# Performance work log

Hardware: AMD Instinct MI355X
Metric: run time of the kernel (lower is better)

The kernel has to match this reference:

```python
"""Hybrid streaming-encoder trunk: interleaved token mixers with DeepNorm post-LN.

Layer i uses token mixer (i mod 2):
  0 -> multi-scale trailing-window pooling mixer (PoolFormer style, 4 channel groups, windows 2/4/8/16)
  1 -> stick-breaking attention (no softmax, no positional encoding, strictly causal)
Every layer is followed by a dense SwiGLU channel mixer.
Residual update per sublayer: x <- LayerNorm(alpha * x + sublayer(x)), alpha = (2*DEPTH)^(1/4).

Inputs:  x (BATCH, SEQ, D_MODEL) float32 plus per-layer parameters.
Output:  (BATCH, SEQ, D_MODEL).
"""
import math
import jax, jax.numpy as jnp
from jax import lax


D_MODEL = 1024
BATCH = 8
SEQ = 4096
DEPTH = 2

N_MIXERS = 2
N_POOL_LAYERS = (DEPTH + N_MIXERS - 1) // N_MIXERS
N_SB_LAYERS = DEPTH // N_MIXERS

POOL_WINDOWS = (2, 4, 8, 16)
N_POOL_GROUPS = len(POOL_WINDOWS)
POOL_GROUP_W = D_MODEL // N_POOL_GROUPS

N_HEADS = 16
HEAD_DIM = D_MODEL // N_HEADS
Q_BLOCK = 128

D_FF = ((8 * D_MODEL // 3 + 255) // 256) * 256

DEEPNORM_ALPHA = (2.0 * DEPTH) ** 0.25
DEEPNORM_BETA = (8.0 * DEPTH) ** -0.25
LN_EPS = 1e-5


def _layer_norm(x, g, b):
    xf = x.astype(jnp.float32)
    mu = jnp.mean(xf, axis=-1, keepdims=True)
    var = jnp.mean(jnp.square(xf - mu), axis=-1, keepdims=True)
    y = (xf - mu) * lax.rsqrt(var + LN_EPS) * g.astype(jnp.float32) + b.astype(jnp.float32)
    return y.astype(x.dtype)


def _pool_mixer(x, w_grp, scale):
    """x: (B,S,D); w_grp: (G,C,C); scale: (D,). Trailing-window mean minus token, per-group linear, channel scale."""
    B, S, D = x.shape
    xg = x.reshape(B, S, N_POOL_GROUPS, POOL_GROUP_W)
    xf = xg.astype(jnp.float32)
    c = jnp.cumsum(xf, axis=1)
    c = jnp.concatenate([jnp.zeros((B, 1, N_POOL_GROUPS, POOL_GROUP_W), jnp.float32), c], axis=1)
    t = jnp.arange(S)
    pooled = []
    for g, w in enumerate(POOL_WINDOWS):
        cg = c[:, :, g]
        hi = cg[:, 1:]
        lo = jnp.pad(cg, ((0, 0), (w - 1, 0), (0, 0)))[:, :S]
        cnt = jnp.minimum(t + 1, w).astype(jnp.float32)[None, :, None]
        pooled.append((hi - lo) / cnt)
    pooled = jnp.stack(pooled, axis=2)
    mix = (pooled - xf).astype(x.dtype)
    y = jnp.einsum('bsgc,gcd->bsgd', mix, w_grp).reshape(B, S, D)
    return y * scale


def _stick_breaking_attention(x, w_qkv, w_o):
    """x: (B,S,D). Strictly causal stick-breaking attention swept in 128-query blocks."""
    B, S, D = x.shape
    qkv = jnp.einsum('bsd,de->bse', x, w_qkv).reshape(B, S, 3, N_HEADS, HEAD_DIM)
    q = jnp.transpose(qkv[:, :, 0], (0, 2, 1, 3))
    k = jnp.transpose(qkv[:, :, 1], (0, 2, 1, 3))
    v = jnp.transpose(qkv[:, :, 2], (0, 2, 1, 3))
    inv_sqrt_d = 1.0 / math.sqrt(HEAD_DIM)
    outs = []
    for blk in range(S // Q_BLOCK):
        q0 = blk * Q_BLOCK
        q1 = q0 + Q_BLOCK
        qb = q[:, :, q0:q1]
        kb = k[:, :, :q1]
        vb = v[:, :, :q1]
        z = jnp.einsum('bhqd,bhkd->bhqk', qb, kb).astype(jnp.float32) * inv_sqrt_d
        qpos = (q0 + jnp.arange(Q_BLOCK))[:, None]
        kpos = jnp.arange(q1)[None, :]
        mask = kpos < qpos
        log_beta = jax.nn.log_sigmoid(z)
        log_1mb = jnp.where(mask, jax.nn.log_sigmoid(-z), 0.0)
        suffix = lax.cumsum(log_1mb, axis=3, reverse=True) - log_1mb
        a = jnp.where(mask, jnp.exp(log_beta + suffix), 0.0)
        outs.append(jnp.einsum('bhqk,bhkd->bhqd', a.astype(vb.dtype), vb))
    o = jnp.concatenate(outs, axis=2)
    o = jnp.transpose(o, (0, 2, 1, 3)).reshape(B, S, D)
    return jnp.einsum('bsd,de->bse', o, w_o)


def _swiglu(x, w_gate, w_up, w_down):
    h = jax.nn.silu(jnp.einsum('bsd,df->bsf', x, w_gate)) * jnp.einsum('bsd,df->bsf', x, w_up)
    return jnp.einsum('bsf,fd->bsd', h, w_down)


def setup_inputs(seed: int = 0) -> dict:
    key = jax.random.key(seed)
    ks = jax.random.split(key, 16)
    f32 = jnp.float32
    D, F, C = D_MODEL, D_FF, POOL_GROUP_W
    x = jax.random.normal(ks[0], (BATCH, SEQ, D), f32)
    ln_mix_g = 1.0 + 0.02 * jax.random.normal(ks[1], (DEPTH, D), f32)
    ln_mix_b = 0.02 * jax.random.normal(ks[2], (DEPTH, D), f32)
    ln_ffn_g = 1.0 + 0.02 * jax.random.normal(ks[3], (DEPTH, D), f32)
    ln_ffn_b = 0.02 * jax.random.normal(ks[4], (DEPTH, D), f32)
    pool_w = jax.random.normal(ks[5], (N_POOL_LAYERS, N_POOL_GROUPS, C, C), f32) * (C ** -0.5) * DEEPNORM_BETA
    pool_scale = 1.0 + 0.02 * jax.random.normal(ks[6], (N_POOL_LAYERS, D), f32)
    w_qk = jax.random.normal(ks[7], (N_SB_LAYERS, D, 2 * D), f32) * (D ** -0.5)
    w_v = jax.random.normal(ks[8], (N_SB_LAYERS, D, D), f32) * (D ** -0.5) * DEEPNORM_BETA
    w_qkv = jnp.concatenate([w_qk, w_v], axis=-1)
    w_o = jax.random.normal(ks[9], (N_SB_LAYERS, D, D), f32) * (D ** -0.5) * DEEPNORM_BETA
    w_gate = jax.random.normal(ks[10], (DEPTH, D, F), f32) * (D ** -0.5)
    w_up = jax.random.normal(ks[11], (DEPTH, D, F), f32) * (D ** -0.5) * DEEPNORM_BETA
    w_down = jax.random.normal(ks[12], (DEPTH, F, D), f32) * (F ** -0.5) * DEEPNORM_BETA
    return {"x": x, "ln_mix_g": ln_mix_g, "ln_mix_b": ln_mix_b, "ln_ffn_g": ln_ffn_g, "ln_ffn_b": ln_ffn_b,
            "pool_w": pool_w, "pool_scale": pool_scale, "w_qkv": w_qkv, "w_o": w_o,
            "w_gate": w_gate, "w_up": w_up, "w_down": w_down}


def reference(x, ln_mix_g, ln_mix_b, ln_ffn_g, ln_ffn_b, pool_w, pool_scale, w_qkv, w_o, w_gate, w_up, w_down):
    for i in range(DEPTH):
        j = i // N_MIXERS
        if i % N_MIXERS == 0:
            m = _pool_mixer(x, pool_w[j], pool_scale[j])
        else:
            m = _stick_breaking_attention(x, w_qkv[j], w_o[j])
        x = _layer_norm(DEEPNORM_ALPHA * x + m, ln_mix_g[i], ln_mix_b[i])
        f = _swiglu(x, w_gate[i], w_up[i], w_down[i])
        x = _layer_norm(DEEPNORM_ALPHA * x + f, ln_ffn_g[i], ln_ffn_b[i])
    return x
```

## Files before the change

kernel.hip:

```cpp
#include <hip/hip_runtime.h>
#include <hip/hip_cooperative_groups.h>
#include <cstdio>
#include <cstdint>
namespace cg = cooperative_groups;

#define LAS __attribute__((address_space(3)))
typedef unsigned short bf16_t;
typedef short bf16x8 __attribute__((ext_vector_type(8)));
typedef float f32x4 __attribute__((ext_vector_type(4)));
typedef float f32x2 __attribute__((ext_vector_type(2)));
typedef float f32x16 __attribute__((ext_vector_type(16)));
typedef unsigned u32x4 __attribute__((ext_vector_type(4)));
typedef unsigned u32x2 __attribute__((ext_vector_type(2)));
typedef short v4i16_t __attribute__((ext_vector_type(4)));

constexpr int SEQ = 4096, NB = 8, M = NB * SEQ, D = 1024, FF = 2816, NGU = 2 * FF, NQKV = 3 * D, NH = 16;
constexpr float ALPHA = 1.41421356237309515f;
constexpr float LN_EPS = 1e-5f;
constexpr float QSCALE = 0.125f * 1.4426950408889634f;

constexpr size_t MiB = 1u << 20;
constexpr size_t WS_BAR = 0;
constexpr size_t WS_VEC = 1 * MiB;
constexpr size_t WS_ST = 2 * MiB;
constexpr size_t WS_WPOOL = 8 * MiB, WS_WQKV = 9 * MiB, WS_WO = 15 * MiB, WS_WGU0 = 17 * MiB, WS_WGU1 = 28 * MiB, WS_WD0 = 39 * MiB, WS_WD1 = 45 * MiB;
constexpr size_t WS_XB = 64 * MiB;
constexpr size_t WS_R = 128 * MiB;
constexpr size_t WS_H = WS_R, WS_Q = WS_R, WS_K = WS_R + 64 * MiB, WS_V = WS_R + 128 * MiB, WS_O = WS_R + 192 * MiB, WS_MIX = WS_R + 192 * MiB;
constexpr size_t WS_END = WS_R + 256 * MiB;
constexpr int V_CS_QKV = 0, V_BW_QKV = 3072, V_CS_GU0 = 6144, V_BW_GU0 = V_CS_GU0 + NGU, V_CS_GU1 = V_BW_GU0 + NGU, V_BW_GU1 = V_CS_GU1 + NGU;
constexpr int VEC_TOT = V_BW_GU1 + NGU;
constexpr size_t WS_VPART = 6 * MiB;

constexpr int RING_BYTES = 131072, EPI_OFF = RING_BYTES, EPI_BYTES = 8192, MISC_OFF = EPI_OFF + EPI_BYTES, LDS_BYTES = MISC_OFF + 256;

__device__ __forceinline__ unsigned f2bf(float f) { unsigned u = __builtin_bit_cast(unsigned, f); return (u + 0x7fffu + ((u >> 16) & 1u)) >> 16; }
__device__ __forceinline__ unsigned pk2(float lo, float hi) { return f2bf(lo) | (f2bf(hi) << 16); }
__device__ __forceinline__ float bfround(float f) { return __builtin_bit_cast(float, f2bf(f) << 16); }
__device__ __forceinline__ unsigned cvt_pk_bf16(float lo, float hi) { unsigned r; asm volatile("v_cvt_pk_bf16_f32 %0, %1, %2" : "=v"(r) : "v"(lo), "v"(hi)); return r; }

namespace pg8 {
constexpr int BM = 256, BK = 64, HALF = 128, HTB = HALF * BK * 2, STAGE_BYTES = 8 * HTB, NXCD = 8, WGM = 8;
__host__ __device__ __forceinline__ int lds_byte(int r, int c) { const int st = (r >> 4) * 2 + (c >> 5), rr = r & 15, cc = c & 31, ob = rr * 64 + cc * 2; return st * 1024 + (ob ^ (((ob >> 9) & 1) << 5)); }
__host__ __device__ __forceinline__ void stage_rc(int b, int& R, int& C) { const int st = b / 1024, sb = b % 1024, swz = sb ^ (((sb >> 9) & 1) << 5); R = (st >> 1) * 16 + swz / 64; C = (st & 1) * 32 + (swz % 64) / 2; }
__host__ __device__ __forceinline__ int perm32(int rho) { const int n = rho >> 4, i = rho & 15; return 8 * (i >> 2) + 4 * n + (i & 3); }

struct Unit { int pm, pn; };
struct Gemm { const bf16_t* A; const bf16_t* Bt; int M, N, K, lda, ldb, acol; };

struct StaticOrder {
    int nM, nN, nwg, G, c;
    __device__ void init(int M_, int N_, int G_, int c_) { nM = M_ / BM; nN = N_ / BM; nwg = nM * nN; G = G_; c = c_; }
    __device__ bool next(int i, Unit& u) const {
        const long L = (long)i * G + c; if (L >= nwg) return false;
        int wgid = (int)L; { const int q = nwg / NXCD, r = nwg % NXCD, xcd = wgid % NXCD, off = wgid / NXCD; wgid = (xcd < r ? xcd * (q + 1) : r * (q + 1) + (xcd - r) * q) + off; }
        const int nig = WGM * nN, gid = wgid / nig, fm = gid * WGM, gsz = (nM - fm) < WGM ? (nM - fm) : WGM;
        u.pm = fm + ((wgid % nig) % gsz); u.pn = (wgid % nig) / gsz; return true;
    }
};

__device__ __forceinline__ void row_stats(const float* st, size_t row, float& mu, float& rstd) {
    const f32x4* p = (const f32x4*)(st + row * 8);
    const f32x4 a = p[0], b = p[1];
    const float mean = ((a.x + a.z) + (b.x + b.z)) * 0.25f;
    const float d0 = a.x - mean, d1 = a.z - mean, d2 = b.x - mean, d3 = b.z - mean;
    const float m2 = (a.y + a.w) + (b.y + b.w) + 256.0f * ((d0 * d0 + d1 * d1) + (d2 * d2 + d3 * d3));
    mu = mean; rstd = 1.0f / sqrtf(m2 * (1.0f / 1024.0f) + LN_EPS);
}


struct EpiSwiglu {
    static constexpr bool PERM = true;
    bf16_t* Hout; const float* st; const float* cs; const float* bw;
    __device__ __forceinline__ void operator()(f32x4 (&acc)[2][2][4][2], const Unit& u, int wr, int wc, int fr, int fq, LAS unsigned char*, int, int) const {
        const int tc = u.pn * BM + wc * 32 + 8 * fq, hc = u.pn * HALF + wc * 32 + 8 * fq;
        f32x4 csv[2][2], bwv[2][2];
#pragma unroll
        for (int bj = 0; bj < 2; ++bj)
#pragma unroll
            for (int n = 0; n < 2; ++n) { csv[bj][n] = *(const f32x4*)(cs + tc + bj * HALF + 4 * n); bwv[bj][n] = *(const f32x4*)(bw + tc + bj * HALF + 4 * n); }
#pragma unroll
        for (int ai = 0; ai < 2; ++ai)
#pragma unroll
            for (int m = 0; m < 4; ++m) {
                const size_t row = (size_t)u.pm * BM + ai * HALF + wr * 64 + m * 16 + fr;
                float mu, rs; row_stats(st, row, mu, rs);
                unsigned w[4];
#pragma unroll
                for (int n = 0; n < 2; ++n) {
                    const f32x4 g = (acc[ai][0][m][n] - mu * csv[0][n]) * rs + bwv[0][n];
                    const f32x4 up = (acc[ai][1][m][n] - mu * csv[1][n]) * rs + bwv[1][n];
                    float h[4];
#pragma unroll
                    for (int e = 0; e < 4; ++e) { const float ex = __builtin_amdgcn_exp2f(g[e] * -1.4426950408889634f); h[e] = g[e] * __builtin_amdgcn_rcpf(1.0f + ex) * up[e]; }
                    w[2 * n] = cvt_pk_bf16(h[0], h[1]); w[2 * n + 1] = cvt_pk_bf16(h[2], h[3]);
                }
                *(u32x4*)(Hout + row * FF + hc) = (u32x4){w[0], w[1], w[2], w[3]};
                if (m & 1) asm volatile("" ::: "memory");
            }
    }
};
struct EpiQkv {
    static constexpr bool PERM = true;
    bf16_t* O; size_t stride; const float* st; const float* cs; const float* bw;
    __device__ __forceinline__ void operator()(f32x4 (&acc)[2][2][4][2], const Unit& u, int wr, int wc, int fr, int fq, LAS unsigned char*, int, int) const {
        const int tc = u.pn * BM + wc * 32 + 8 * fq; const int t = u.pn >> 2; const int oc = (u.pn & 3) * BM + wc * 32 + 8 * fq;
        bf16_t* base = O + (size_t)t * stride; const float sc = (t == 0) ? QSCALE : 1.0f;
        f32x4 csv[2][2], bwv[2][2];
#pragma unroll
        for (int bj = 0; bj < 2; ++bj)
#pragma unroll
            for (int n = 0; n < 2; ++n) { csv[bj][n] = *(const f32x4*)(cs + tc + bj * HALF + 4 * n); bwv[bj][n] = *(const f32x4*)(bw + tc + bj * HALF + 4 * n); }
#pragma unroll
        for (int ai = 0; ai < 2; ++ai)
#pragma unroll
            for (int m = 0; m < 4; ++m) {
                const size_t row = (size_t)u.pm * BM + ai * HALF + wr * 64 + m * 16 + fr;
                float mu, rs; row_stats(st, row, mu, rs);
#pragma unroll
                for (int bj = 0; bj < 2; ++bj) {
                    const f32x4 v0 = ((acc[ai][bj][m][0] - mu * csv[bj][0]) * rs + bwv[bj][0]) * sc;
                    const f32x4 v1 = ((acc[ai][bj][m][1] - mu * csv[bj][1]) * rs + bwv[bj][1]) * sc;
                    *(u32x4*)(base + row * D + oc + bj * HALF) = (u32x4){cvt_pk_bf16(v0[0], v0[1]), cvt_pk_bf16(v0[2], v0[3]), cvt_pk_bf16(v1[0], v1[1]), cvt_pk_bf16(v1[2], v1[3])};
                }
                if (m & 1) asm volatile("" ::: "memory");
            }
    }
};
template <int MODE> struct EpiRes {
    static constexpr bool PERM = false;
    const float* base; float* y; bf16_t* yb; const float* stp; float* sto; const float* v0; const float* v1;
    __device__ __forceinline__ void operator()(f32x4 (&acc)[2][2][4][2], const Unit& u, int wr, int wc, int fr, int fq, LAS unsigned char* el, int wid, int lane) const {
        LAS f32x2* P = (LAS f32x2*)el;
        const int col0 = u.pn * BM + wc * 32 + 4 * fq;
        f32x4 ga[2][2], gb[2][2];
#pragma unroll
        for (int bj = 0; bj < 2; ++bj)
#pragma unroll
            for (int n = 0; n < 2; ++n) { const int c = col0 + bj * HALF + n * 16; ga[bj][n] = *(const f32x4*)(v0 + c); if (MODE == 1) gb[bj][n] = *(const f32x4*)(v1 + c) * ALPHA; else gb[bj][n] = (f32x4){0.f, 0.f, 0.f, 0.f}; }
#pragma unroll
        for (int ai = 0; ai < 2; ++ai)
#pragma unroll
            for (int m = 0; m < 4; ++m) {
                const int rl = ai * HALF + wr * 64 + m * 16 + fr; const size_t row = (size_t)u.pm * BM + rl; const size_t off = row * D + col0;
                float mu = 0.f, rs = 0.f; if (MODE == 1) { row_stats(stp, row, mu, rs); rs *= ALPHA; }
                float s = 0.f;
#pragma unroll
                for (int bj = 0; bj < 2; ++bj)
#pragma unroll
                    for (int n = 0; n < 2; ++n) {
                        const f32x4 bs = *(const f32x4*)(base + off + bj * HALF + n * 16); f32x4 v;
                        if (MODE == 0) v = bs * ALPHA + acc[ai][bj][m][n] * ga[bj][n];
                        else v = (bs - mu) * rs * ga[bj][n] + gb[bj][n] + acc[ai][bj][m][n];
                        acc[ai][bj][m][n] = v; s += (v[0] + v[1]) + (v[2] + v[3]);
                        *(f32x4*)(y + off + bj * HALF + n * 16) = v;
                        if (yb) *(u32x2*)(yb + off + bj * HALF + n * 16) = (u32x2){cvt_pk_bf16(v[0], v[1]), cvt_pk_bf16(v[2], v[3])};
                    }
                s += __shfl_xor(s, 16); s += __shfl_xor(s, 32);
                const float mw = s * (1.0f / 64.0f); float q = 0.f;
#pragma unroll
                for (int bj = 0; bj < 2; ++bj)
#pragma unroll
                    for (int n = 0; n < 2; ++n) { const f32x4 d = acc[ai][bj][m][n] - mw; q += (d[0] * d[0] + d[1] * d[1]) + (d[2] * d[2] + d[3] * d[3]); }
                q += __shfl_xor(q, 16); q += __shfl_xor(q, 32);
                if (fq == 0) P[rl * 4 + wc] = (f32x2){mw, q};
                asm volatile("" ::: "memory");
            }
        asm volatile("s_waitcnt lgkmcnt(0)" ::: "memory"); __builtin_amdgcn_s_barrier(); asm volatile("" ::: "memory");
        if (lane < 32) {
            const int row = wid * 32 + lane;
            const f32x2 a = P[row * 4 + 0], b = P[row * 4 + 1], c = P[row * 4 + 2], d = P[row * 4 + 3];
            const float mt = ((a.x + b.x) + (c.x + d.x)) * 0.25f;
            const float da = a.x - mt, db = b.x - mt, dc = c.x - mt, dd = d.x - mt;
            const float m2 = (a.y + b.y) + (c.y + d.y) + 64.0f * ((da * da + db * db) + (dc * dc + dd * dd));
            *(f32x2*)(sto + ((size_t)u.pm * BM + row) * 8 + u.pn * 2) = (f32x2){mt, m2};
        }
        asm volatile("s_waitcnt lgkmcnt(0)" ::: "memory"); __builtin_amdgcn_s_barrier(); asm volatile("" ::: "memory");
    }
};

template <class Epi, class Sched>
__device__ __forceinline__ void gemm_phase(LAS unsigned char* lds, LAS unsigned char* el, const Gemm g, const Sched& S, const Epi& E) {
    int tid = threadIdx.x; asm volatile("" : "+v"(tid));
    const int wid = __builtin_amdgcn_readfirstlane(tid >> 6), lane = tid & 63, wr = wid >> 2, wc = wid & 3, fr = lane & 15, fq = lane >> 4;
    int K = g.K; asm volatile("" : "+s"(K));
    const int nt = K / BK;
    unsigned voffA[2], voffB[2];
#pragma unroll
    for (int i = 0; i < 2; ++i) { int R, C; stage_rc(tid * 16 + i * 8192, R, C); const int Rb = Epi::PERM ? ((R & ~31) + perm32(R & 31)) : R;
        voffA[i] = (unsigned)(R * g.lda + C) * 2u; voffB[i] = (unsigned)(Rb * g.ldb + C) * 2u; }
    const size_t kstep = (size_t)(BK * 2);
    const size_t hstepA = (size_t)HALF * g.lda * 2, hstepB = (size_t)HALF * g.ldb * 2, tstepA = 2 * hstepA, tstepB = 2 * hstepB, cstepA = (size_t)g.acol * 2;
    const unsigned ldsw = (unsigned)wid * 1024u;
    const int aoff = lds_byte(wr * 64 + fr, fq * 8), boff = lds_byte(wc * 32 + fr, fq * 8);
#define PG8_SA(b, h) (((b) * 2 + (h)) * HTB)
#define PG8_SB(b, h) ((4 + (b) * 2 + (h)) * HTB)
#define PG8_STAGE(bufoff, gbase, voff) do { _Pragma("unroll") for (int _i = 0; _i < 2; ++_i) \
        __builtin_amdgcn_global_load_lds((const unsigned*)((const char*)(gbase) + (voff)[_i]), (LAS unsigned*)(lds + (bufoff) + ldsw + _i * 8192), 16, 0, 0); } while (0)
#define PG8_LDA(dst, b, h) do { _Pragma("unroll") for (int m = 0; m < 4; ++m) _Pragma("unroll") for (int k = 0; k < 2; ++k) dst[m][k] = *(const LAS bf16x8*)(lds + PG8_SA(b, h) + aoff + m * 2048 + k * 1024); } while (0)
#define PG8_LDB(dst, b, h) do { _Pragma("unroll") for (int n = 0; n < 2; ++n) _Pragma("unroll") for (int k = 0; k < 2; ++k) dst[n][k] = *(const LAS bf16x8*)(lds + PG8_SB(b, h) + boff + n * 2048 + k * 1024); } while (0)
#define PG8_MMA(ai, bj, At, Bt) do { __builtin_amdgcn_s_setprio(1); _Pragma("unroll") for (int m = 0; m < 4; ++m) _Pragma("unroll") for (int n = 0; n < 2; ++n) _Pragma("unroll") for (int k = 0; k < 2; ++k) \
        acc[ai][bj][m][n] = __builtin_amdgcn_mfma_f32_16x16x32_bf16(Bt[n][k], At[m][k], acc[ai][bj][m][n], 0, 0, 0); __builtin_amdgcn_s_setprio(0); } while (0)
#define PG8_WAIT_V(n) asm volatile("s_waitcnt vmcnt(" #n ")" ::: "memory")
#define PG8_WAIT_L(n) asm volatile("s_waitcnt lgkmcnt(" #n ")" ::: "memory")
#define PG8_BAR __builtin_amdgcn_s_barrier()
#define PG8_SCHED __builtin_amdgcn_sched_barrier(0)
    Unit cur, nxt; int ui = 0;
    if (!S.next(0, cur)) return;
    f32x4 acc[2][2][4][2];
#pragma unroll
    for (int a = 0; a < 2; ++a)
#pragma unroll
        for (int b = 0; b < 2; ++b)
#pragma unroll
            for (int m = 0; m < 4; ++m)
#pragma unroll
                for (int n = 0; n < 2; ++n) acc[a][b][m][n] = (f32x4){0.f, 0.f, 0.f, 0.f};
    bf16x8 At[4][2], B0[2][2], B1[2][2];
    const char* cA = (const char*)g.A + (size_t)cur.pm * tstepA + (size_t)cur.pn * cstepA; const char* cB = (const char*)g.Bt + (size_t)cur.pn * tstepB;
    PG8_STAGE(PG8_SB(0, 0), cB, voffB); PG8_STAGE(PG8_SB(0, 1), cB + hstepB, voffB); PG8_STAGE(PG8_SA(0, 0), cA, voffA); PG8_STAGE(PG8_SA(0, 1), cA + hstepA, voffA);
    if (wr == 1) PG8_BAR;
    PG8_WAIT_V(2); PG8_BAR;
    PG8_STAGE(PG8_SB(1, 0), cB + kstep, voffB); PG8_STAGE(PG8_SA(1, 0), cA + kstep, voffA); PG8_STAGE(PG8_SB(1, 1), cB + hstepB + kstep, voffB);
    PG8_WAIT_V(6); PG8_BAR;
    for (;;) {
        const bool has_next = S.next(ui + 1, nxt);
        const char* nA = has_next ? (const char*)g.A + (size_t)nxt.pm * tstepA + (size_t)nxt.pn * cstepA : cA; const char* nB = has_next ? (const char*)g.Bt + (size_t)nxt.pn * tstepB : cB;
        for (int t = 0; t < nt; t += 2) {
            const bool last = (t == nt - 2);
            const char* a1 = cA + (size_t)(t + 1) * kstep;
            const char* a2 = last ? nA : cA + (size_t)(t + 2) * kstep; const char* b2 = last ? nB : cB + (size_t)(t + 2) * kstep;
            const char* a3 = a2 + kstep; const char* b3 = b2 + kstep;
            PG8_LDB(B0, 0, 0); PG8_LDB(B1, 0, 1); PG8_SCHED; PG8_LDA(At, 0, 0); PG8_STAGE(PG8_SA(1, 1), a1 + hstepA, voffA);
            PG8_WAIT_V(8); PG8_WAIT_L(0); PG8_BAR; PG8_MMA(0, 0, At, B0); PG8_MMA(0, 1, At, B1); PG8_BAR; PG8_SCHED;
            PG8_LDA(At, 0, 1); PG8_STAGE(PG8_SB(0, 0), b2, voffB); PG8_STAGE(PG8_SB(0, 1), b2 + hstepB, voffB); PG8_STAGE(PG8_SA(0, 0), a2, voffA);
            PG8_WAIT_V(8); PG8_WAIT_L(0); PG8_BAR; PG8_MMA(1, 0, At, B0); PG8_MMA(1, 1, At, B1); PG8_BAR; PG8_SCHED;
            PG8_LDB(B0, 1, 0); PG8_LDB(B1, 1, 1); PG8_SCHED; PG8_LDA(At, 1, 0); PG8_STAGE(PG8_SA(0, 1), a2 + hstepA, voffA);
            PG8_WAIT_V(8); PG8_WAIT_L(0); PG8_BAR; PG8_MMA(0, 0, At, B0); PG8_MMA(0, 1, At, B1); PG8_BAR; PG8_SCHED;
            PG8_LDA(At, 1, 1); PG8_STAGE(PG8_SB(1, 0), b3, voffB); PG8_STAGE(PG8_SB(1, 1), b3 + hstepB, voffB); PG8_STAGE(PG8_SA(1, 0), a3, voffA);
            PG8_WAIT_V(8); PG8_WAIT_L(0); PG8_BAR; PG8_MMA(1, 0, At, B0); PG8_MMA(1, 1, At, B1); PG8_BAR; PG8_SCHED;
        }
        if (wr == 0) PG8_BAR;
        { Unit eu = cur; int efr = fr, efq = fq, elane = lane;
          asm volatile("" : "+s"(eu.pm), "+s"(eu.pn), "+v"(efr), "+v"(efq), "+v"(elane));
          E(acc, eu, wr, wc, efr, efq, el, wid, elane); }
        if (!has_next) break;
#pragma unroll
        for (int a = 0; a < 2; ++a)
#pragma unroll
            for (int b = 0; b < 2; ++b)
#pragma unroll
                for (int m = 0; m < 4; ++m)
#pragma unroll
                    for (int n = 0; n < 2; ++n) acc[a][b][m][n] = (f32x4){0.f, 0.f, 0.f, 0.f};
        cur = nxt; cA = nA; cB = nB; ++ui;
        if (wr == 1) PG8_BAR;
    }
    PG8_WAIT_V(0);
    PG8_BAR;
#undef PG8_SA
#undef PG8_SB
#undef PG8_STAGE
#undef PG8_LDA
#undef PG8_LDB
#undef PG8_MMA
#undef PG8_WAIT_V
#undef PG8_WAIT_L
#undef PG8_BAR
#undef PG8_SCHED
}
}

__device__ __forceinline__ int crow(int r, int hi) { return (r & 3) + 8 * (r >> 2) + 4 * hi; }
__device__ __forceinline__ void attn_phase(LAS unsigned char* lds, const bf16_t* Q, const bf16_t* Kp, const bf16_t* Vp, bf16_t* O, int blk, int G) {
    int tid = threadIdx.x; asm volatile("" : "+v"(tid));
    const int lane = tid & 63, r32 = lane & 31, hi = lane >> 5;
    const int wid = __builtin_amdgcn_readfirstlane(tid >> 6);
    LAS unsigned char* vbuf = lds + wid * 8192;
    LAS bf16_t* obuf = (LAS bf16_t*)(vbuf + 4096);
    LAS unsigned char* vrd = vbuf + ((lane >> 4) & 1) * 32 + (lane & 3) * 8 + (4 * hi + ((lane & 15) >> 2)) * 64;
    LAS bf16x8* vw = (LAS bf16x8*)(vbuf + (lane & 1) * 2048 + (lane >> 1) * 64);
    for (int u = blk; u < (NB * NH * SEQ) / 256; u += G) {
        const int bh = u >> 4, qblk = ((u & 15) << 3) + wid;
        const int b = bh >> 4, h = bh & 15;
        const size_t rowb = (size_t)b * SEQ;
        const bf16_t* qp = Q + (rowb + (size_t)qblk * 32 + r32) * D + h * 64 + hi * 32;
        bf16x8 qf[4];
#pragma unroll
        for (int d0 = 0; d0 < 4; ++d0) qf[d0] = *(const bf16x8*)(qp + d0 * 8);
        const bf16_t* kp = Kp + (rowb + r32) * D + h * 64 + hi * 32;
        const bf16_t* vp = Vp + (rowb + (lane >> 1)) * D + h * 64 + (lane & 1) * 32;
        bf16x8 kf[4], vr[4];
#pragma unroll
        for (int d0 = 0; d0 < 4; ++d0) { kf[d0] = *(const bf16x8*)(kp + (size_t)qblk * 32 * D + d0 * 8); vr[d0] = *(const bf16x8*)(vp + (size_t)qblk * 32 * D + d0 * 8); }
        f32x16 o0, o1;
#pragma unroll
        for (int r = 0; r < 16; ++r) { o0[r] = 0.f; o1[r] = 0.f; }
        float carry = 1.0f;
        for (int kt = qblk; kt >= 0; --kt) {
#pragma unroll
            for (int c = 0; c < 4; ++c) vw[c] = vr[c];
            f32x16 s;
#pragma unroll
            for (int r = 0; r < 16; ++r) s[r] = 0.f;
#pragma unroll
            for (int d0 = 0; d0 < 4; ++d0) s = __builtin_amdgcn_mfma_f32_32x32x16_bf16(kf[d0], qf[d0], s, 0, 0, 0);
            if (kt > 0) {
#pragma unroll
                for (int d0 = 0; d0 < 4; ++d0) { kf[d0] = *(const bf16x8*)(kp + (size_t)(kt - 1) * 32 * D + d0 * 8); vr[d0] = *(const bf16x8*)(vp + (size_t)(kt - 1) * 32 * D + d0 * 8); }
            }
            const bool diag = (kt == qblk);
            float e[16], om[16];
#pragma unroll
            for (int r = 0; r < 16; ++r) {
                float ev = __builtin_amdgcn_exp2f(fminf(s[r], 126.0f));
                if (diag && crow(r, hi) >= r32) ev = 0.f;
                e[r] = ev; om[r] = __builtin_amdgcn_rcpf(1.0f + ev);
            }
            float p32[4], p321[4], gp[4], oth[4];
#pragma unroll
            for (int g = 0; g < 4; ++g) { p32[g] = om[4 * g + 3] * om[4 * g + 2]; p321[g] = p32[g] * om[4 * g + 1]; gp[g] = p321[g] * om[4 * g]; }
#pragma unroll
            for (int g = 0; g < 4; ++g) {
                const unsigned own = __float_as_uint(gp[g]);
                auto rr = __builtin_amdgcn_permlane32_swap(own, own, false, false);
                oth[g] = __uint_as_float(rr[0] != own ? rr[0] : rr[1]);
            }
            float E[4];
            E[3] = carry * (hi ? 1.0f : oth[3]);
            E[2] = E[3] * (gp[3] * (hi ? oth[3] : oth[2]));
            E[1] = E[2] * (gp[2] * (hi ? oth[2] : oth[1]));
            E[0] = E[1] * (gp[1] * (hi ? oth[1] : oth[0]));
            carry = E[0] * (gp[0] * (hi ? oth[0] : 1.0f));
            float a[16];
#pragma unroll
            for (int g = 0; g < 4; ++g) {
                a[4 * g + 3] = e[4 * g + 3] * om[4 * g + 3] * E[g];
                a[4 * g + 2] = e[4 * g + 2] * om[4 * g + 2] * (E[g] * om[4 * g + 3]);
                a[4 * g + 1] = e[4 * g + 1] * om[4 * g + 1] * (E[g] * p32[g]);
                a[4 * g + 0] = e[4 * g + 0] * om[4 * g + 0] * (E[g] * p321[g]);
            }
            const u32x4 pw0 = {cvt_pk_bf16(a[0], a[1]), cvt_pk_bf16(a[2], a[3]), cvt_pk_bf16(a[4], a[5]), cvt_pk_bf16(a[6], a[7])};
            const u32x4 pw1 = {cvt_pk_bf16(a[8], a[9]), cvt_pk_bf16(a[10], a[11]), cvt_pk_bf16(a[12], a[13]), cvt_pk_bf16(a[14], a[15])};
            const bf16x8 pa0 = __builtin_bit_cast(bf16x8, pw0), pa1 = __builtin_bit_cast(bf16x8, pw1);
#pragma unroll
            for (int dblk = 0; dblk < 2; ++dblk) {
                const v4i16_t l0 = __builtin_amdgcn_ds_read_tr16_b64_v4i16((LAS v4i16_t*)(vrd + dblk * 2048));
                const v4i16_t h0 = __builtin_amdgcn_ds_read_tr16_b64_v4i16((LAS v4i16_t*)(vrd + dblk * 2048 + 512));
                const v4i16_t l1 = __builtin_amdgcn_ds_read_tr16_b64_v4i16((LAS v4i16_t*)(vrd + dblk * 2048 + 1024));
                const v4i16_t h1 = __builtin_amdgcn_ds_read_tr16_b64_v4i16((LAS v4i16_t*)(vrd + dblk * 2048 + 1536));
                const bf16x8 vf0 = {l0[0], l0[1], l0[2], l0[3], h0[0], h0[1], h0[2], h0[3]};
                const bf16x8 vf1 = {l1[0], l1[1], l1[2], l1[3], h1[0], h1[1], h1[2], h1[3]};
                if (dblk == 0) { o0 = __builtin_amdgcn_mfma_f32_32x32x16_bf16(pa0, vf0, o0, 0, 0, 0); o0 = __builtin_amdgcn_mfma_f32_32x32x16_bf16(pa1, vf1, o0, 0, 0, 0); }
                else           { o1 = __builtin_amdgcn_mfma_f32_32x32x16_bf16(pa0, vf0, o1, 0, 0, 0); o1 = __builtin_amdgcn_mfma_f32_32x32x16_bf16(pa1, vf1, o1, 0, 0, 0); }
            }
            if (!__any(carry >= 1.17549435e-38f)) break;
        }
#pragma unroll
        for (int r = 0; r < 16; ++r) { const int orow = crow(r, hi); obuf[orow * 64 + r32] = (bf16_t)f2bf(o0[r]); obuf[orow * 64 + 32 + r32] = (bf16_t)f2bf(o1[r]); }
        bf16_t* Ow = O + (rowb + (size_t)qblk * 32) * D + h * 64;
#pragma unroll
        for (int i = 0; i < 4; ++i) { const int row = i * 8 + (lane >> 3), ch = lane & 7; const u32x4 v = *(const LAS u32x4*)(obuf + row * 64 + ch * 8); *(u32x4*)(Ow + (size_t)row * D + ch * 8) = v; }
    }
}

template <int RMAP, int FOLD>
__device__ __forceinline__ void transpose_item(const float* W, int K, int N, bf16_t* WT, int row_off, const float* gk, const float* bk, float* csp, float* bwp, LAS float* scr, int item, int lane) {
    const int nblk = N / 32, kb = item / nblk, nb = item % nblk, k0 = 64 * kb, n0 = 32 * nb;
#pragma unroll 16
    for (int i = 0; i < 32; ++i) { const int kk = 2 * i + (lane >> 5); scr[kk * 33 + (lane & 31)] = W[(size_t)(k0 + kk) * N + n0 + (lane & 31)]; }
    asm volatile("s_waitcnt lgkmcnt(0)" ::: "memory");
    const int c = lane & 7;
    f32x4 g0 = {1.f, 1.f, 1.f, 1.f}, g1 = {1.f, 1.f, 1.f, 1.f};
    if (FOLD) { g0 = *(const f32x4*)(gk + k0 + 8 * c); g1 = *(const f32x4*)(gk + k0 + 8 * c + 4); }
#pragma unroll
    for (int j = 0; j < 4; ++j) { const int n = (lane >> 3) + 8 * j; const LAS float* s = scr + (8 * c) * 33 + n;
        u32x4 o; o.x = pk2(s[0 * 33] * g0[0], s[1 * 33] * g0[1]); o.y = pk2(s[2 * 33] * g0[2], s[3 * 33] * g0[3]); o.z = pk2(s[4 * 33] * g1[0], s[5 * 33] * g1[1]); o.w = pk2(s[6 * 33] * g1[2], s[7 * 33] * g1[3]);
        const int nn = n0 + n; const int orow = RMAP ? ((nn >> 7) * 256 + (nn & 127) + row_off) : (row_off + nn);
        *(u32x4*)(WT + (size_t)orow * K + k0 + 8 * c) = o; }
    if (FOLD) {
        const int n = lane & 31, kh = lane >> 5; float cs = 0.f, bw = 0.f;
#pragma unroll 8
        for (int i = 0; i < 32; ++i) { const int kk = kh * 32 + i; const float w = scr[kk * 33 + n]; cs += bfround(w * gk[k0 + kk]); bw += w * bk[k0 + kk]; }
        cs += __shfl_xor(cs, 32); bw += __shfl_xor(bw, 32);
        if (kh == 0) { const int nn = n0 + n; const int orow = RMAP ? ((nn >> 7) * 256 + (nn & 127) + row_off) : (row_off + nn); csp[(size_t)kb * VEC_TOT + orow] = cs; bwp[(size_t)kb * VEC_TOT + orow] = bw; }
    }
    asm volatile("s_waitcnt lgkmcnt(0)" ::: "memory");
}
__device__ __forceinline__ void mix_run(const float* x, bf16_t* mix, int run, int lane) {
    const int t0 = (run & 255) * 16; const size_t row0 = (size_t)run * 16;
    const float* xr = x + row0 * D + 4 * lane;
    f32x4 S[4];
#pragma unroll
    for (int j = 0; j < 4; ++j) { const int w = 2 << j; f32x4 s = {0.f, 0.f, 0.f, 0.f};
#pragma unroll
        for (int i = 1; i < w; ++i) if (t0 - i >= 0) s += *(const f32x4*)(xr - (ptrdiff_t)i * D + 256 * j);
        S[j] = s; }
#pragma unroll 4
    for (int tt = 0; tt < 16; ++tt) {
        const int t = t0 + tt;
#pragma unroll
        for (int j = 0; j < 4; ++j) { const int w = 2 << j;
            const f32x4 xv = *(const f32x4*)(xr + (ptrdiff_t)tt * D + 256 * j);
            S[j] += xv;
            const int cnt = (t + 1 < w) ? (t + 1) : w; const float inv = 1.0f / (float)cnt;
            const f32x4 mx = S[j] * inv - xv;
            *(u32x2*)(mix + (row0 + tt) * D + 256 * j + 4 * lane) = (u32x2){pk2(mx[0], mx[1]), pk2(mx[2], mx[3])};
            if (t - w + 1 >= 0) S[j] -= *(const f32x4*)(xr + (ptrdiff_t)(tt - w + 1) * D + 256 * j);
        }
    }
}

#define XB_TMO      128
#define XB_XCNT(j)  (256  + 64 * (j))
#define XB_XSUB(j)  (1280 + 64 * (j))
#define XB_XGEN(j)  (2304 + 64 * (j))
#define XB_TOP      3328
#define XB_TOPGEN   3392
#define XCD_BAR_WORDS 3456
#define XB_SPIN_CAP (1u << 22)
__device__ __forceinline__ unsigned xb_ld(unsigned* p)              { return __hip_atomic_load(p, __ATOMIC_RELAXED, __HIP_MEMORY_SCOPE_AGENT); }
__device__ __forceinline__ unsigned xb_add(unsigned* p, unsigned v) { return __hip_atomic_fetch_add(p, v, __ATOMIC_RELAXED, __HIP_MEMORY_SCOPE_AGENT); }
__device__ __forceinline__ unsigned xb_xcc_id() { return (unsigned)__builtin_amdgcn_s_getreg((3 << 11) | 20) & 0xFu; }
#define XB_SPIN(cond, bar) do { unsigned _sp = 0; while (cond) { __builtin_amdgcn_s_sleep(1); \
    if ((++_sp & 255u) == 0u) { if (xb_ld(&(bar)[XB_TMO])) break; if (_sp > XB_SPIN_CAP) { atomicAdd(&(bar)[XB_TMO], 1u); break; } } } } while (0)
struct XcdBarrier { unsigned* bar; unsigned x; volatile LAS unsigned* st; };
__device__ __forceinline__ XcdBarrier xcd_barrier_post(unsigned* bar, volatile LAS unsigned* st) {
    XcdBarrier b; b.bar = bar; b.x = xb_xcc_id(); b.st = st;
    if (threadIdx.x == 0) (void)xb_add(&bar[XB_XCNT(b.x)], 1u);
    return b;
}
__device__ __forceinline__ void xcd_barrier_complete(unsigned* bar, unsigned x, unsigned& nloc, unsigned& nx) {
    const unsigned G = gridDim.x * gridDim.y * gridDim.z;
    unsigned sum, cnt, mine, sp = 0u;
    for (;;) {
        sum = 0u; cnt = 0u; mine = 0u;
#pragma unroll
        for (unsigned j = 0; j < 16; ++j) { const unsigned c = xb_ld(&bar[XB_XCNT(j)]); sum += c; cnt += (c > 0u) ? 1u : 0u; mine = (j == x) ? c : mine; }
        if (sum == G) break;
        __builtin_amdgcn_s_sleep(1);
        if ((++sp & 255u) == 0u) { if (xb_ld(&bar[XB_TMO])) break; if (sp > XB_SPIN_CAP) { atomicAdd(&bar[XB_TMO], 1u); break; } }
    }
    nloc = mine > 0u ? mine : 1u; nx = cnt > 0u ? cnt : 1u;
}
__device__ __forceinline__ void xcd_barrier(const XcdBarrier& b) {
    asm volatile("s_waitcnt vmcnt(0)" ::: "memory");
    __syncthreads();
    if (threadIdx.x == 0) {
        unsigned* bar = b.bar;
        __builtin_amdgcn_s_waitcnt(0);
        unsigned nloc = b.st[0], nx = b.st[1];
        if (nloc == 0u) { xcd_barrier_complete(bar, b.x, nloc, nx); b.st[0] = nloc; b.st[1] = nx; }
        const unsigned old = xb_add(&bar[XB_XSUB(b.x)], 1u);
        const unsigned gen = old / nloc;
        if (old + 1u == (gen + 1u) * nloc) {
            __builtin_amdgcn_fence(__ATOMIC_RELEASE, "agent");
            asm volatile("s_waitcnt vmcnt(0)" ::: "memory");
            const unsigned og = xb_add(&bar[XB_TOP], 1u);
            const unsigned tg = og / nx;
            if (og + 1u == (tg + 1u) * nx) xb_add(&bar[XB_TOPGEN], 1u);
            else XB_SPIN(xb_ld(&bar[XB_TOPGEN]) == tg, bar);
            __builtin_amdgcn_fence(__ATOMIC_ACQUIRE, "agent");
            xb_add(&bar[XB_XGEN(b.x)], 1u);
            asm volatile("s_waitcnt vmcnt(0)" ::: "memory");
        } else {
            XB_SPIN(xb_ld(&bar[XB_XGEN(b.x)]) == gen, bar);
            __builtin_amdgcn_fence(__ATOMIC_ACQUIRE, "agent");
            asm volatile("s_waitcnt vmcnt(0)" ::: "memory");
        }
    }
    __syncthreads();
}

#ifndef USE_CG_SYNC
#define USE_CG_SYNC 0
#endif

struct Args { const float* in[12]; float* out; unsigned char* ws; };
__global__ void __launch_bounds__(512, 2) fwd_megakernel(Args args) {
    extern __shared__ __attribute__((aligned(16))) unsigned char lds_raw[];
    LAS unsigned char* lds = (LAS unsigned char*)lds_raw;
    LAS unsigned char* el = lds + EPI_OFF;
    volatile LAS unsigned* MISC = (volatile LAS unsigned*)(lds + MISC_OFF);
    const int tid = threadIdx.x, wave = __builtin_amdgcn_readfirstlane(tid >> 6);
    const int G = gridDim.x, blk = blockIdx.x;
    cg::grid_group grid = cg::this_grid();
    unsigned char* ws = args.ws;
    const float* x = args.in[0]; const float* ln_mix_g = args.in[1]; const float* ln_mix_b = args.in[2]; const float* ln_ffn_g = args.in[3]; const float* ln_ffn_b = args.in[4];
    const float* pool_w = args.in[5]; const float* pool_scale = args.in[6]; const float* w_qkv = args.in[7]; const float* w_o = args.in[8];
    const float* w_gate = args.in[9]; const float* w_up = args.in[10]; const float* w_down = args.in[11];
    float* Y = args.out;
    float* vec = (float*)(ws + WS_VEC);
    float* ST1 = (float*)(ws + WS_ST), *ST2 = (float*)(ws + WS_ST + 1 * MiB), *ST3 = (float*)(ws + WS_ST + 2 * MiB), *ST4 = (float*)(ws + WS_ST + 3 * MiB);
    bf16_t* WPOOL = (bf16_t*)(ws + WS_WPOOL), *WQKV = (bf16_t*)(ws + WS_WQKV), *WO = (bf16_t*)(ws + WS_WO), *WGU0 = (bf16_t*)(ws + WS_WGU0), *WGU1 = (bf16_t*)(ws + WS_WGU1), *WD0 = (bf16_t*)(ws + WS_WD0), *WD1 = (bf16_t*)(ws + WS_WD1);
    bf16_t* XB = (bf16_t*)(ws + WS_XB), *HB = (bf16_t*)(ws + WS_H), *QB = (bf16_t*)(ws + WS_Q), *KB = (bf16_t*)(ws + WS_K), *VB = (bf16_t*)(ws + WS_V), *OB = (bf16_t*)(ws + WS_O), *MIX = (bf16_t*)(ws + WS_MIX);

    if (tid < 64) MISC[tid] = 0u;
    __syncthreads();
#if USE_CG_SYNC
#define GRID_BAR() grid.sync()
#else
    if (args.ws == nullptr) grid.sync();
    XcdBarrier bar = xcd_barrier_post((unsigned*)(ws + WS_BAR), MISC + 8);
#define GRID_BAR() xcd_barrier(bar)
#endif

    {
        int lane = tid & 63; asm volatile("" : "+v"(lane));
        const int gw = blk * 8 + wave, NGW = G * 8;
        for (int run = gw; run < M / 16; run += NGW) mix_run(x, MIX, run, lane);
        LAS float* scr = (LAS float*)(lds + wave * 16384);
        float* vp = (float*)(ws + WS_VPART);
        constexpr int I_POOL = 4 * 4 * 8, I_QKV = 16 * 96, I_WO = 16 * 32, I_G = 16 * 88, I_D = 44 * 32;
        constexpr int NITEMS = I_POOL + I_QKV + I_WO + 4 * I_G + 2 * I_D;
        for (int it = gw; it < NITEMS; it += NGW) {
            int r = it;
            if (r < I_POOL) { const int g = r >> 5; transpose_item<0, 0>(pool_w + (size_t)g * 65536, 256, 256, WPOOL, g * 256, nullptr, nullptr, nullptr, nullptr, scr, r & 31, lane); continue; } r -= I_POOL;
            if (r < I_QKV) { transpose_item<0, 1>(w_qkv, D, NQKV, WQKV, 0, ln_ffn_g, ln_ffn_b, vp + V_CS_QKV, vp + V_BW_QKV, scr, r, lane); continue; } r -= I_QKV;
            if (r < I_WO) { transpose_item<0, 0>(w_o, D, D, WO, 0, nullptr, nullptr, nullptr, nullptr, scr, r, lane); continue; } r -= I_WO;
            if (r < I_G) { transpose_item<1, 1>(w_gate, D, FF, WGU0, 0, ln_mix_g, ln_mix_b, vp + V_CS_GU0, vp + V_BW_GU0, scr, r, lane); continue; } r -= I_G;
            if (r < I_G) { transpose_item<1, 1>(w_up, D, FF, WGU0, 128, ln_mix_g, ln_mix_b, vp + V_CS_GU0, vp + V_BW_GU0, scr, r, lane); continue; } r -= I_G;
            if (r < I_G) { transpose_item<1, 1>(w_gate + (size_t)D * FF, D, FF, WGU1, 0, ln_mix_g + D, ln_mix_b + D, vp + V_CS_GU1, vp + V_BW_GU1, scr, r, lane); continue; } r -= I_G;
            if (r < I_G) { transpose_item<1, 1>(w_up + (size_t)D * FF, D, FF, WGU1, 128, ln_mix_g + D, ln_mix_b + D, vp + V_CS_GU1, vp + V_BW_GU1, scr, r, lane); continue; } r -= I_G;
            if (r < I_D) { transpose_item<0, 0>(w_down, FF, D, WD0, 0, nullptr, nullptr, nullptr, nullptr, scr, r, lane); continue; } r -= I_D;
            transpose_item<0, 0>(w_down + (size_t)FF * D, FF, D, WD1, 0, nullptr, nullptr, nullptr, nullptr, scr, r, lane);
        }
    }
    GRID_BAR();
    { int idx = blk * 512 + tid; asm volatile("" : "+v"(idx));
      if (idx < VEC_TOT) { const float* vp = (const float*)(ws + WS_VPART) + idx; float a = 0.f;
#pragma unroll
          for (int k = 0; k < 16; ++k) a += vp[(size_t)k * VEC_TOT];
          vec[idx] = a; } }
    pg8::StaticOrder S;
    { pg8::Gemm g{MIX, WPOOL, M, D, 256, D, 256, 256}; S.init(M, D, G, blk);
      pg8::EpiRes<0> E{x, Y, XB, nullptr, ST1, pool_scale, nullptr};
      pg8::gemm_phase(lds, el, g, S, E); }
    GRID_BAR();
    { pg8::Gemm g{XB, WGU0, M, NGU, D, D, D, 0}; S.init(M, NGU, G, blk);
      pg8::EpiSwiglu E{HB, ST1, vec + V_CS_GU0, vec + V_BW_GU0};
      pg8::gemm_phase(lds, el, g, S, E); }
    GRID_BAR();
    { pg8::Gemm g{HB, WD0, M, D, FF, FF, FF, 0}; S.init(M, D, G, blk);
      pg8::EpiRes<1> E{Y, Y, XB, ST1, ST2, ln_mix_g, ln_mix_b};
      pg8::gemm_phase(lds, el, g, S, E); }
    GRID_BAR();
    { pg8::Gemm g{XB, WQKV, M, NQKV, D, D, D, 0}; S.init(M, NQKV, G, blk);
      pg8::EpiQkv E{QB, (size_t)M * D, ST2, vec + V_CS_QKV, vec + V_BW_QKV};
      pg8::gemm_phase(lds, el, g, S, E); }
    GRID_BAR();
    attn_phase(lds, QB, KB, VB, OB, blk, G);
    GRID_BAR();
    { pg8::Gemm g{OB, WO, M, D, D, D, D, 0}; S.init(M, D, G, blk);
      pg8::EpiRes<1> E{Y, Y, XB, ST2, ST3, ln_ffn_g, ln_ffn_b};
      pg8::gemm_phase(lds, el, g, S, E); }
    GRID_BAR();
    { pg8::Gemm g{XB, WGU1, M, NGU, D, D, D, 0}; S.init(M, NGU, G, blk);
      pg8::EpiSwiglu E{HB, ST3, vec + V_CS_GU1, vec + V_BW_GU1};
      pg8::gemm_phase(lds, el, g, S, E); }
    GRID_BAR();
    { pg8::Gemm g{HB, WD1, M, D, FF, FF, FF, 0}; S.init(M, D, G, blk);
      pg8::EpiRes<1> E{Y, Y, nullptr, ST3, ST4, ln_mix_g + D, ln_mix_b + D};
      pg8::gemm_phase(lds, el, g, S, E); }
    GRID_BAR();
    {
        int lane = tid & 63; asm volatile("" : "+v"(lane));
        const int gw = blk * 8 + wave, NGW = G * 8;
        const float* gg = ln_ffn_g + D; const float* bb = ln_ffn_b + D;
        f32x4 gv[4], bv[4];
#pragma unroll
        for (int j = 0; j < 4; ++j) { gv[j] = *(const f32x4*)(gg + 256 * j + 4 * lane); bv[j] = *(const f32x4*)(bb + 256 * j + 4 * lane); }
        for (int row = gw; row < M; row += NGW) {
            float mu, rs; pg8::row_stats(ST4, (size_t)row, mu, rs);
            float* yr = Y + (size_t)row * D + 4 * lane;
#pragma unroll
            for (int j = 0; j < 4; ++j) { const f32x4 v = *(const f32x4*)(yr + 256 * j); *(f32x4*)(yr + 256 * j) = (v - mu) * rs * gv[j] + bv[j]; }
        }
    }
}

extern "C" void kernel_launch(void* const* d_in, const int* in_sizes, int n_in, void* d_out, int out_size, void* d_ws, size_t ws_size, hipStream_t stream) {
    static int grid = 0;
    if (grid == 0) {
        if (n_in != 12 || in_sizes[0] != M * D || out_size != M * D || ws_size < WS_END) { fprintf(stderr, "kernel_launch: unexpected shapes (n_in %d, in0 %d, out %d, ws %zu)\n", n_in, n_in > 0 ? in_sizes[0] : -1, out_size, ws_size); grid = -1; return; }
        int dev = 0, cus = 0, per_cu = 0;
        if (hipGetDevice(&dev) != hipSuccess || hipDeviceGetAttribute(&cus, hipDeviceAttributeMultiprocessorCount, dev) != hipSuccess) { grid = -1; return; }
        if (hipFuncSetAttribute((const void*)fwd_megakernel, hipFuncAttributeMaxDynamicSharedMemorySize, LDS_BYTES) != hipSuccess) { fprintf(stderr, "kernel_launch: hipFuncSetAttribute failed\n"); grid = -1; return; }
        if (hipOccupancyMaxActiveBlocksPerMultiprocessor(&per_cu, (const void*)fwd_megakernel, 512, LDS_BYTES) != hipSuccess || per_cu < 1) { fprintf(stderr, "kernel_launch: occupancy query gave %d\n", per_cu); per_cu = 1; }
        (void)hipGetLastError();
        grid = cus * per_cu; if (grid > 256) grid = 256;
    }
    if (grid < 0) return;
    (void)hipMemsetAsync((char*)d_ws + WS_BAR, 0, XCD_BAR_WORDS * 4, stream);
    Args a{};
    for (int i = 0; i < 12; ++i) a.in[i] = (const float*)d_in[i];
    a.out = (float*)d_out; a.ws = (unsigned char*)d_ws;
    void* kargs[] = {&a};
    hipError_t e = hipLaunchCooperativeKernel((const void*)fwd_megakernel, dim3(grid), dim3(512), kargs, LDS_BYTES, stream);
    if (e != hipSuccess) fprintf(stderr, "kernel_launch: cooperative launch failed: %s (grid %d)\n", hipGetErrorString(e), grid);
}
```

Measured before the change: 1.825 ms.

## Switch activations to fp16 and keep residual stream in half precision only

Replaces bf16 conversions and MFMA instructions with fp16 equivalents across the GEMMs and the attention. It also drops the fp32 residual copy in the output buffer. The residual stream is now kept only as a 16-bit tensor in XB, and the final LayerNorm expands it to fp32 for the output. This removes the fp32 residual reads and writes in every residual epilogue. The cost is lower precision in the residual path and possible fp16 overflow or range issues versus bf16.

After: 1.719 ms. 1.06x faster.

```diff
diff --git a/kernel.hip b/kernel.hip
--- a/kernel.hip
+++ b/kernel.hip
@@ -34,10 +34,15 @@
 
 constexpr int RING_BYTES = 131072, EPI_OFF = RING_BYTES, EPI_BYTES = 8192, MISC_OFF = EPI_OFF + EPI_BYTES, LDS_BYTES = MISC_OFF + 256;
 
-__device__ __forceinline__ unsigned f2bf(float f) { unsigned u = __builtin_bit_cast(unsigned, f); return (u + 0x7fffu + ((u >> 16) & 1u)) >> 16; }
-__device__ __forceinline__ unsigned pk2(float lo, float hi) { return f2bf(lo) | (f2bf(hi) << 16); }
-__device__ __forceinline__ float bfround(float f) { return __builtin_bit_cast(float, f2bf(f) << 16); }
-__device__ __forceinline__ unsigned cvt_pk_bf16(float lo, float hi) { unsigned r; asm volatile("v_cvt_pk_bf16_f32 %0, %1, %2" : "=v"(r) : "v"(lo), "v"(hi)); return r; }
+typedef _Float16 h16x8 __attribute__((ext_vector_type(8)));
+typedef _Float16 h16x4 __attribute__((ext_vector_type(4)));
+typedef _Float16 h16x2 __attribute__((ext_vector_type(2)));
+__device__ __forceinline__ unsigned f2bf(float f) { return (unsigned)__builtin_bit_cast(unsigned short, (_Float16)f); }
+__device__ __forceinline__ unsigned pk2(float lo, float hi) { const h16x2 p = {(_Float16)lo, (_Float16)hi}; return __builtin_bit_cast(unsigned, p); }
+__device__ __forceinline__ float bfround(float f) { return (float)(_Float16)f; }
+__device__ __forceinline__ unsigned cvt_pk_bf16(float lo, float hi) { return pk2(lo, hi); }
+__device__ __forceinline__ f32x4 h4_to_f4(u32x2 raw) { return __builtin_convertvector(__builtin_bit_cast(h16x4, raw), f32x4); }
+__device__ __forceinline__ u32x2 f4_to_h4(f32x4 v) { return __builtin_bit_cast(u32x2, __builtin_convertvector(v, h16x4)); }
 
 namespace pg8 {
 constexpr int BM = 256, BK = 64, HALF = 128, HTB = HALF * BK * 2, STAGE_BYTES = 8 * HTB, NXCD = 8, WGM = 8;
@@ -129,7 +134,7 @@
 };
 template <int MODE> struct EpiRes {
     static constexpr bool PERM = false;
-    const float* base; float* y; bf16_t* yb; const float* stp; float* sto; const float* v0; const float* v1;
+    const void* base; bf16_t* y; const float* stp; float* sto; const float* v0; const float* v1;
     __device__ __forceinline__ void operator()(f32x4 (&acc)[2][2][4][2], const Unit& u, int wr, int wc, int fr, int fq, LAS unsigned char* el, int wid, int lane) const {
         LAS f32x2* P = (LAS f32x2*)el;
         const int col0 = u.pn * BM + wc * 32 + 4 * fq;
@@ -149,12 +154,13 @@
                 for (int bj = 0; bj < 2; ++bj)
 #pragma unroll
                     for (int n = 0; n < 2; ++n) {
-                        const f32x4 bs = *(const f32x4*)(base + off + bj * HALF + n * 16); f32x4 v;
-                        if (MODE == 0) v = bs * ALPHA + acc[ai][bj][m][n] * ga[bj][n];
-                        else v = (bs - mu) * rs * ga[bj][n] + gb[bj][n] + acc[ai][bj][m][n];
+                        f32x4 v;
+                        if (MODE == 0) { const f32x4 bs = *(const f32x4*)((const float*)base + off + bj * HALF + n * 16); v = bs * ALPHA + acc[ai][bj][m][n] * ga[bj][n]; }
+                        else { const f32x4 bs = h4_to_f4(*(const u32x2*)((const bf16_t*)base + off + bj * HALF + n * 16)); v = (bs - mu) * rs * ga[bj][n] + gb[bj][n] + acc[ai][bj][m][n]; }
+                        const u32x2 hv = f4_to_h4(v);
+                        *(u32x2*)(y + off + bj * HALF + n * 16) = hv;
+                        v = h4_to_f4(hv);
                         acc[ai][bj][m][n] = v; s += (v[0] + v[1]) + (v[2] + v[3]);
-                        *(f32x4*)(y + off + bj * HALF + n * 16) = v;
-                        if (yb) *(u32x2*)(yb + off + bj * HALF + n * 16) = (u32x2){cvt_pk_bf16(v[0], v[1]), cvt_pk_bf16(v[2], v[3])};
                     }
                 s += __shfl_xor(s, 16); s += __shfl_xor(s, 32);
                 const float mw = s * (1.0f / 64.0f); float q = 0.f;
@@ -200,7 +206,7 @@
 #define PG8_LDA(dst, b, h) do { _Pragma("unroll") for (int m = 0; m < 4; ++m) _Pragma("unroll") for (int k = 0; k < 2; ++k) dst[m][k] = *(const LAS bf16x8*)(lds + PG8_SA(b, h) + aoff + m * 2048 + k * 1024); } while (0)
 #define PG8_LDB(dst, b, h) do { _Pragma("unroll") for (int n = 0; n < 2; ++n) _Pragma("unroll") for (int k = 0; k < 2; ++k) dst[n][k] = *(const LAS bf16x8*)(lds + PG8_SB(b, h) + boff + n * 2048 + k * 1024); } while (0)
 #define PG8_MMA(ai, bj, At, Bt) do { __builtin_amdgcn_s_setprio(1); _Pragma("unroll") for (int m = 0; m < 4; ++m) _Pragma("unroll") for (int n = 0; n < 2; ++n) _Pragma("unroll") for (int k = 0; k < 2; ++k) \
-        acc[ai][bj][m][n] = __builtin_amdgcn_mfma_f32_16x16x32_bf16(Bt[n][k], At[m][k], acc[ai][bj][m][n], 0, 0, 0); __builtin_amdgcn_s_setprio(0); } while (0)
+        acc[ai][bj][m][n] = __builtin_amdgcn_mfma_f32_16x16x32_f16(__builtin_bit_cast(h16x8, Bt[n][k]), __builtin_bit_cast(h16x8, At[m][k]), acc[ai][bj][m][n], 0, 0, 0); __builtin_amdgcn_s_setprio(0); } while (0)
 #define PG8_WAIT_V(n) asm volatile("s_waitcnt vmcnt(" #n ")" ::: "memory")
 #define PG8_WAIT_L(n) asm volatile("s_waitcnt lgkmcnt(" #n ")" ::: "memory")
 #define PG8_BAR __builtin_amdgcn_s_barrier()
@@ -304,7 +310,7 @@
 #pragma unroll
             for (int r = 0; r < 16; ++r) s[r] = 0.f;
 #pragma unroll
-            for (int d0 = 0; d0 < 4; ++d0) s = __builtin_amdgcn_mfma_f32_32x32x16_bf16(kf[d0], qf[d0], s, 0, 0, 0);
+            for (int d0 = 0; d0 < 4; ++d0) s = __builtin_amdgcn_mfma_f32_32x32x16_f16(__builtin_bit_cast(h16x8, kf[d0]), __builtin_bit_cast(h16x8, qf[d0]), s, 0, 0, 0);
             if (kt > 0) {
 #pragma unroll
                 for (int d0 = 0; d0 < 4; ++d0) { kf[d0] = *(const bf16x8*)(kp + (size_t)(kt - 1) * 32 * D + d0 * 8); vr[d0] = *(const bf16x8*)(vp + (size_t)(kt - 1) * 32 * D + d0 * 8); }
@@ -351,8 +357,8 @@
                 const v4i16_t h1 = __builtin_amdgcn_ds_read_tr16_b64_v4i16((LAS v4i16_t*)(vrd + dblk * 2048 + 1536));
                 const bf16x8 vf0 = {l0[0], l0[1], l0[2], l0[3], h0[0], h0[1], h0[2], h0[3]};
                 const bf16x8 vf1 = {l1[0], l1[1], l1[2], l1[3], h1[0], h1[1], h1[2], h1[3]};
-                if (dblk == 0) { o0 = __builtin_amdgcn_mfma_f32_32x32x16_bf16(pa0, vf0, o0, 0, 0, 0); o0 = __builtin_amdgcn_mfma_f32_32x32x16_bf16(pa1, vf1, o0, 0, 0, 0); }
-                else           { o1 = __builtin_amdgcn_mfma_f32_32x32x16_bf16(pa0, vf0, o1, 0, 0, 0); o1 = __builtin_amdgcn_mfma_f32_32x32x16_bf16(pa1, vf1, o1, 0, 0, 0); }
+                if (dblk == 0) { o0 = __builtin_amdgcn_mfma_f32_32x32x16_f16(__builtin_bit_cast(h16x8, pa0), __builtin_bit_cast(h16x8, vf0), o0, 0, 0, 0); o0 = __builtin_amdgcn_mfma_f32_32x32x16_f16(__builtin_bit_cast(h16x8, pa1), __builtin_bit_cast(h16x8, vf1), o0, 0, 0, 0); }
+                else           { o1 = __builtin_amdgcn_mfma_f32_32x32x16_f16(__builtin_bit_cast(h16x8, pa0), __builtin_bit_cast(h16x8, vf0), o1, 0, 0, 0); o1 = __builtin_amdgcn_mfma_f32_32x32x16_f16(__builtin_bit_cast(h16x8, pa1), __builtin_bit_cast(h16x8, vf1), o1, 0, 0, 0); }
             }
             if (!__any(carry >= 1.17549435e-38f)) break;
         }
@@ -489,11 +495,10 @@
     const float* x = args.in[0]; const float* ln_mix_g = args.in[1]; const float* ln_mix_b = args.in[2]; const float* ln_ffn_g = args.in[3]; const float* ln_ffn_b = args.in[4];
     const float* pool_w = args.in[5]; const float* pool_scale = args.in[6]; const float* w_qkv = args.in[7]; const float* w_o = args.in[8];
     const float* w_gate = args.in[9]; const float* w_up = args.in[10]; const float* w_down = args.in[11];
-    float* Y = args.out;
     float* vec = (float*)(ws + WS_VEC);
     float* ST1 = (float*)(ws + WS_ST), *ST2 = (float*)(ws + WS_ST + 1 * MiB), *ST3 = (float*)(ws + WS_ST + 2 * MiB), *ST4 = (float*)(ws + WS_ST + 3 * MiB);
     bf16_t* WPOOL = (bf16_t*)(ws + WS_WPOOL), *WQKV = (bf16_t*)(ws + WS_WQKV), *WO = (bf16_t*)(ws + WS_WO), *WGU0 = (bf16_t*)(ws + WS_WGU0), *WGU1 = (bf16_t*)(ws + WS_WGU1), *WD0 = (bf16_t*)(ws + WS_WD0), *WD1 = (bf16_t*)(ws + WS_WD1);
-    bf16_t* XB = (bf16_t*)(ws + WS_XB), *HB = (bf16_t*)(ws + WS_H), *QB = (bf16_t*)(ws + WS_Q), *KB = (bf16_t*)(ws + WS_K), *VB = (bf16_t*)(ws + WS_V), *OB = (bf16_t*)(ws + WS_O), *MIX = (bf16_t*)(ws + WS_MIX);
+    bf16_t* XB = (bf16_t*)(ws + WS_XB)  , *HB = (bf16_t*)(ws + WS_H), *QB = (bf16_t*)(ws + WS_Q), *KB = (bf16_t*)(ws + WS_K), *VB = (bf16_t*)(ws + WS_V), *OB = (bf16_t*)(ws + WS_O), *MIX = (bf16_t*)(ws + WS_MIX);
 
     if (tid < 64) MISC[tid] = 0u;
     __syncthreads();
@@ -534,7 +539,7 @@
           vec[idx] = a; } }
     pg8::StaticOrder S;
     { pg8::Gemm g{MIX, WPOOL, M, D, 256, D, 256, 256}; S.init(M, D, G, blk);
-      pg8::EpiRes<0> E{x, Y, XB, nullptr, ST1, pool_scale, nullptr};
+      pg8::EpiRes<0> E{x, XB, nullptr, ST1, pool_scale, nullptr};
       pg8::gemm_phase(lds, el, g, S, E); }
     GRID_BAR();
     { pg8::Gemm g{XB, WGU0, M, NGU, D, D, D, 0}; S.init(M, NGU, G, blk);
@@ -542,7 +547,7 @@
       pg8::gemm_phase(lds, el, g, S, E); }
     GRID_BAR();
     { pg8::Gemm g{HB, WD0, M, D, FF, FF, FF, 0}; S.init(M, D, G, blk);
-      pg8::EpiRes<1> E{Y, Y, XB, ST1, ST2, ln_mix_g, ln_mix_b};
+      pg8::EpiRes<1> E{XB, XB, ST1, ST2, ln_mix_g, ln_mix_b};
       pg8::gemm_phase(lds, el, g, S, E); }
     GRID_BAR();
     { pg8::Gemm g{XB, WQKV, M, NQKV, D, D, D, 0}; S.init(M, NQKV, G, blk);
@@ -552,7 +557,7 @@
     attn_phase(lds, QB, KB, VB, OB, blk, G);
     GRID_BAR();
     { pg8::Gemm g{OB, WO, M, D, D, D, D, 0}; S.init(M, D, G, blk);
-      pg8::EpiRes<1> E{Y, Y, XB, ST2, ST3, ln_ffn_g, ln_ffn_b};
+      pg8::EpiRes<1> E{XB, XB, ST2, ST3, ln_ffn_g, ln_ffn_b};
       pg8::gemm_phase(lds, el, g, S, E); }
     GRID_BAR();
     { pg8::Gemm g{XB, WGU1, M, NGU, D, D, D, 0}; S.init(M, NGU, G, blk);
@@ -560,7 +565,7 @@
       pg8::gemm_phase(lds, el, g, S, E); }
     GRID_BAR();
     { pg8::Gemm g{HB, WD1, M, D, FF, FF, FF, 0}; S.init(M, D, G, blk);
-      pg8::EpiRes<1> E{Y, Y, nullptr, ST3, ST4, ln_mix_g + D, ln_mix_b + D};
+      pg8::EpiRes<1> E{XB, XB, ST3, ST4, ln_mix_g + D, ln_mix_b + D};
       pg8::gemm_phase(lds, el, g, S, E); }
     GRID_BAR();
     {
@@ -572,9 +577,9 @@
         for (int j = 0; j < 4; ++j) { gv[j] = *(const f32x4*)(gg + 256 * j + 4 * lane); bv[j] = *(const f32x4*)(bb + 256 * j + 4 * lane); }
         for (int row = gw; row < M; row += NGW) {
             float mu, rs; pg8::row_stats(ST4, (size_t)row, mu, rs);
-            float* yr = Y + (size_t)row * D + 4 * lane;
-#pragma unroll
-            for (int j = 0; j < 4; ++j) { const f32x4 v = *(const f32x4*)(yr + 256 * j); *(f32x4*)(yr + 256 * j) = (v - mu) * rs * gv[j] + bv[j]; }
+            const bf16_t* yr = XB + (size_t)row * D + 4 * lane; float* orow = args.out + (size_t)row * D + 4 * lane;
+#pragma unroll
+            for (int j = 0; j < 4; ++j) { const f32x4 v = h4_to_f4(*(const u32x2*)(yr + 256 * j)); *(f32x4*)(orow + 256 * j) = (v - mu) * rs * gv[j] + bv[j]; }
         }
     }
 }
```
